# Kernel tuning notes

Hardware: AMD Instinct MI355X
Metric: run time of the kernel (lower is better)

Reference implementation:

```python
"""Hybrid bidirectional encoder trunk: 2 layers of Hymba-style parallel head groups.

Each layer: RMSNorm -> one combined input projection whose columns are split among
three token mixers that all read the same normalised input:
  A) multi-head latent attention (low-rank q / kv compression, decoupled rotary key)
  B) LongNet dilated sliding-window attention, mixture of (window, dilation) patterns
     (128,1), (512,4), (2048,16) combined by softmax denominators
  C) grouped-query attention with per-head q/k RMSNorm and 2-D axial rotary positions
Each mixer's output is RMS-normalised with its own gain, the three are concatenated
over head groups and sent through one output projection, then residual add.
Then RMSNorm -> SwiGLU FFN -> residual add. One final RMSNorm.

Input  x: (BATCH, SEQ, D_MODEL) float32
Output  : (BATCH, SEQ, D_MODEL)
"""
import jax, jax.numpy as jnp
from jax import lax

D_MODEL = 2048
BATCH = 4
SEQ = 4096
DEPTH = 2

HEAD_DIM = 128
ROPE_THETA = 10000.0
GRID_W = 64
Q_BLOCK = 128
EPS = 1e-6
NEG = -1e30

A_HEADS = 4
A_Q_RANK = 512
A_KV_RANK = 512
A_NOPE = 128
A_ROPE = 64
A_V = 128
B_HEADS = 6
B_PATTERNS = ((128, 1), (512, 4), (2048, 16))
B_BLOCK = 64
C_HEADS = 6
C_KV_HEADS = 2
C_GROUP = C_HEADS // C_KV_HEADS

A_WIDTH = A_HEADS * A_V
B_WIDTH = B_HEADS * HEAD_DIM
C_WIDTH = C_HEADS * HEAD_DIM
MIX_WIDTH = A_WIDTH + B_WIDTH + C_WIDTH

IN_A = A_Q_RANK + A_KV_RANK + A_ROPE
IN_B = 3 * B_WIDTH
IN_C = C_WIDTH + 2 * C_KV_HEADS * HEAD_DIM
IN_WIDTH = IN_A + IN_B + IN_C

D_FF = -(-8 * D_MODEL // (3 * 256)) * 256


def rms_norm(x, g):
    xf = x.astype(jnp.float32)
    y = xf * lax.rsqrt(jnp.mean(xf * xf, axis=-1, keepdims=True) + EPS)
    return (y * g.astype(jnp.float32)).astype(x.dtype)


def rope_angles(pos, dim):
    inv = ROPE_THETA ** (-jnp.arange(0, dim, 2, dtype=jnp.float32) / dim)
    return pos.astype(jnp.float32)[:, None] * inv[None, :]


def apply_rope(x, ang):
    cos = jnp.cos(ang)[:, None, :]
    sin = jnp.sin(ang)[:, None, :]
    x1, x2 = jnp.split(x.astype(jnp.float32), 2, axis=-1)
    out = jnp.concatenate([x1 * cos - x2 * sin, x2 * cos + x1 * sin], axis=-1)
    return out.astype(x.dtype)


def dense_block_attention(q, k, v, scale):
    B, S, Hkv, G, Dk = q.shape
    nb = S // Q_BLOCK
    qb = jnp.moveaxis(q.reshape(B, nb, Q_BLOCK, Hkv, G, Dk), 1, 0)

    def attend(qblk):
        s = jnp.einsum('bqhgd,bkhd->bhgqk', qblk, k, preferred_element_type=jnp.float32) * scale
        p = jax.nn.softmax(s, axis=-1).astype(v.dtype)
        return jnp.einsum('bhgqk,bkhd->bqhgd', p, v)

    o = lax.map(attend, qb)
    return jnp.moveaxis(o, 0, 1).reshape(B, S, Hkv, G, v.shape[-1])


def dilated_pattern(q, k, v, window, dilation):
    B, S, H, D = q.shape
    half = window // (2 * dilation)
    L = S // dilation
    nb = -(-L // B_BLOCK)
    Lp = nb * B_BLOCK

    def to_res(t):
        return jnp.moveaxis(t.reshape(B, L, dilation, H, D), 2, 1)

    qr = jnp.pad(to_res(q), ((0, 0), (0, 0), (0, Lp - L), (0, 0), (0, 0)))
    kpad = ((0, 0), (0, 0), (B_BLOCK, Lp - L + B_BLOCK), (0, 0), (0, 0))
    kr = jnp.pad(to_res(k), kpad).reshape(B, dilation, nb + 2, B_BLOCK, H, D)
    vr = jnp.pad(to_res(v), kpad).reshape(B, dilation, nb + 2, B_BLOCK, H, D)
    qb = qr.reshape(B, dilation, nb, B_BLOCK, H, D)
    kb = jnp.concatenate([kr[:, :, :-2], kr[:, :, 1:-1], kr[:, :, 2:]], axis=3)
    vb = jnp.concatenate([vr[:, :, :-2], vr[:, :, 1:-1], vr[:, :, 2:]], axis=3)

    qi = jnp.arange(nb)[:, None] * B_BLOCK + jnp.arange(B_BLOCK)[None, :]
    kj = jnp.arange(nb)[:, None] * B_BLOCK - B_BLOCK + jnp.arange(3 * B_BLOCK)[None, :]
    rel = kj[:, None, :] - qi[:, :, None]
    mask = (jnp.abs(rel) <= half) & (kj[:, None, :] >= 0) & (kj[:, None, :] < L)

    s = jnp.einsum('brnqhd,brnkhd->brnhqk', qb, kb, preferred_element_type=jnp.float32) * (D ** -0.5)
    s = jnp.where(mask[:, None, :, :], s, NEG)
    m = jnp.max(s, axis=-1, keepdims=True)
    e = jnp.exp(s - m)
    den = jnp.sum(e, axis=-1)
    o = jnp.einsum('brnhqk,brnkhd->brnqhd', e.astype(v.dtype), vb, preferred_element_type=jnp.float32)
    o = o / jnp.moveaxis(den, -1, -2)[..., None]
    lse = jnp.moveaxis(m[..., 0] + jnp.log(den), -1, -2)

    def from_res(t):
        t = t.reshape((B, dilation, Lp) + t.shape[4:])[:, :, :L]
        return jnp.moveaxis(t, 1, 2).reshape((B, S) + t.shape[3:])

    return from_res(o), from_res(lse)


def mixer_mla(pa, q_norm, w_uq, kv_norm, w_ukv, ang_a):
    B, S, _ = pa.shape
    c_q, c_kv, k_rope = jnp.split(pa, [A_Q_RANK, A_Q_RANK + A_KV_RANK], axis=-1)
    q = (rms_norm(c_q, q_norm) @ w_uq).reshape(B, S, A_HEADS, A_NOPE + A_ROPE)
    q_nope, q_rope = jnp.split(q, [A_NOPE], axis=-1)
    q_rope = apply_rope(q_rope, ang_a)
    k_rope = apply_rope(k_rope[:, :, None, :], ang_a)
    kv = (rms_norm(c_kv, kv_norm) @ w_ukv).reshape(B, S, A_HEADS, A_NOPE + A_V)
    k_nope, v = jnp.split(kv, [A_NOPE], axis=-1)
    q_full = jnp.concatenate([q_nope, q_rope], axis=-1)[:, :, :, None, :]
    k_full = jnp.concatenate([k_nope, jnp.broadcast_to(k_rope, (B, S, A_HEADS, A_ROPE))], axis=-1)
    o = dense_block_attention(q_full, k_full, v, (A_NOPE + A_ROPE) ** -0.5)
    return o.reshape(B, S, A_WIDTH)


def mixer_dilated(pb, ang_1d):
    B, S, _ = pb.shape
    q, k, v = [t.reshape(B, S, B_HEADS, HEAD_DIM) for t in jnp.split(pb, 3, axis=-1)]
    q = apply_rope(q, ang_1d)
    k = apply_rope(k, ang_1d)
    outs, lses = [], []
    for window, dilation in B_PATTERNS:
        o, lse = dilated_pattern(q, k, v, window, dilation)
        outs.append(o)
        lses.append(lse)
    w = jax.nn.softmax(jnp.stack(lses, axis=0), axis=0)
    o = jnp.sum(w[..., None] * jnp.stack(outs, axis=0), axis=0)
    return o.astype(pb.dtype).reshape(B, S, B_WIDTH)


def mixer_axial_gqa(pc, q_norm, k_norm, ang_row, ang_col):
    B, S, _ = pc.shape
    q, k, v = jnp.split(pc, [C_WIDTH, C_WIDTH + C_KV_HEADS * HEAD_DIM], axis=-1)
    q = rms_norm(q.reshape(B, S, C_HEADS, HEAD_DIM), q_norm)
    k = rms_norm(k.reshape(B, S, C_KV_HEADS, HEAD_DIM), k_norm)
    v = v.reshape(B, S, C_KV_HEADS, HEAD_DIM)
    hd = HEAD_DIM // 2

    def axial(t):
        return jnp.concatenate([apply_rope(t[..., :hd], ang_row), apply_rope(t[..., hd:], ang_col)], axis=-1)

    q = axial(q).reshape(B, S, C_KV_HEADS, C_GROUP, HEAD_DIM)
    k = axial(k)
    o = dense_block_attention(q, k, v, HEAD_DIM ** -0.5)
    return o.reshape(B, S, C_WIDTH)


def setup_inputs(seed: int = 0) -> dict:
    key = jax.random.key(seed)
    ks = jax.random.split(key, 20)
    f32 = jnp.float32

    def nrm(k, shape, scale):
        return jax.random.normal(k, shape, f32) * scale

    def gain(k, shape):
        return 1.0 + 0.02 * jax.random.normal(k, shape, f32)

    return {
        "x": jax.random.normal(ks[0], (BATCH, SEQ, D_MODEL), f32),
        "attn_norm": gain(ks[1], (DEPTH, D_MODEL)),
        "w_in": nrm(ks[2], (DEPTH, D_MODEL, IN_WIDTH), D_MODEL ** -0.5),
        "a_q_norm": gain(ks[3], (DEPTH, A_Q_RANK)),
        "a_w_uq": nrm(ks[4], (DEPTH, A_Q_RANK, A_HEADS * (A_NOPE + A_ROPE)), A_Q_RANK ** -0.5),
        "a_kv_norm": gain(ks[5], (DEPTH, A_KV_RANK)),
        "a_w_ukv": nrm(ks[6], (DEPTH, A_KV_RANK, A_HEADS * (A_NOPE + A_V)), A_KV_RANK ** -0.5),
        "c_q_norm": gain(ks[7], (DEPTH, HEAD_DIM)),
        "c_k_norm": gain(ks[8], (DEPTH, HEAD_DIM)),
        "out_norm": gain(ks[9], (DEPTH, MIX_WIDTH)),
        "w_out": nrm(ks[10], (DEPTH, MIX_WIDTH, D_MODEL), MIX_WIDTH ** -0.5),
        "ffn_norm": gain(ks[11], (DEPTH, D_MODEL)),
        "w_gate": nrm(ks[12], (DEPTH, D_MODEL, D_FF), D_MODEL ** -0.5),
        "w_up": nrm(ks[13], (DEPTH, D_MODEL, D_FF), D_MODEL ** -0.5),
        "w_down": nrm(ks[14], (DEPTH, D_FF, D_MODEL), D_FF ** -0.5),
        "final_norm": gain(ks[15], (D_MODEL,)),
    }


def reference(x, attn_norm, w_in, a_q_norm, a_w_uq, a_kv_norm, a_w_ukv, c_q_norm, c_k_norm,
              out_norm, w_out, ffn_norm, w_gate, w_up, w_down, final_norm):
    B, S, _ = x.shape
    rows = S // GRID_W
    pos = jnp.arange(S, dtype=jnp.int32)
    row = jnp.repeat(jnp.arange(rows, dtype=jnp.int32), GRID_W)
    col = jnp.tile(jnp.arange(GRID_W, dtype=jnp.int32), rows)
    ang_1d = rope_angles(pos, HEAD_DIM)
    ang_a = rope_angles(pos, A_ROPE)
    ang_row = rope_angles(row, HEAD_DIM // 2)
    ang_col = rope_angles(col, HEAD_DIM // 2)

    for l in range(DEPTH):
        h = rms_norm(x, attn_norm[l])
        proj = jnp.einsum('bsd,de->bse', h, w_in[l])
        pa, pb, pc = jnp.split(proj, [IN_A, IN_A + IN_B], axis=-1)
        ya = mixer_mla(pa, a_q_norm[l], a_w_uq[l], a_kv_norm[l], a_w_ukv[l], ang_a)
        yb = mixer_dilated(pb, ang_1d)
        yc = mixer_axial_gqa(pc, c_q_norm[l], c_k_norm[l], ang_row, ang_col)
        g = out_norm[l]
        y = jnp.concatenate([
            rms_norm(ya, g[:A_WIDTH]),
            rms_norm(yb, g[A_WIDTH:A_WIDTH + B_WIDTH]),
            rms_norm(yc, g[A_WIDTH + B_WIDTH:]),
        ], axis=-1).astype(x.dtype)
        x = x + jnp.einsum('bse,ed->bsd', y, w_out[l])
        h = rms_norm(x, ffn_norm[l])
        ff = jax.nn.silu(h @ w_gate[l]) * (h @ w_up[l])
        x = x + ff @ w_down[l]
    return rms_norm(x, final_norm)
```

## Files before the change

### kernel.hip

```cpp
#include <hip/hip_runtime.h>
#include <hip/hip_cooperative_groups.h>
#include <cstdio>
#include <cstdint>
namespace cg = cooperative_groups;

#ifndef PROBE_ATT
#define PROBE_ATT 0
#endif
#ifndef PROBE_GEMM
#define PROBE_GEMM 0
#endif
#ifndef PROBE_ELEM
#define PROBE_ELEM 0
#endif
#ifndef MK_SINGLE
#define MK_SINGLE 1
#endif

#define LAS __attribute__((address_space(3)))
typedef unsigned short bf16_t;
typedef short bf16x8 __attribute__((ext_vector_type(8)));
typedef short s16x4 __attribute__((ext_vector_type(4)));
typedef float f32x4 __attribute__((ext_vector_type(4)));
typedef float f32x2 __attribute__((ext_vector_type(2)));
// ... 433 lines not shown
}
__device__ __forceinline__ int v_st(int k, int c) { const int kk = (k & ~0xC) | ((k & 4) << 1) | ((k & 8) >> 1); return ((kk >> 3) * 4 + (c >> 5)) * 512 + ((kk & 7) * 32 + (c & 31)) * 2; }
__device__ __forceinline__ int v_rd_base(int lane) { return ((lane & 3) << 3) | (((lane >> 2) & 3) << 6) | (((lane >> 4) & 1) << 5) | (((lane >> 5) & 1) << 8); }
constexpr int v_rd_off(int d0, int ks, int half) { return d0 * 512 + ks * 4096 + half * 2048; }
template <int OFF> __device__ __forceinline__ s16x4 tr_read(int vb) {
    s16x4 r; asm volatile("ds_read_b64_tr_b16 %0, %1 offset:%2" : "=&v"(r) : "v"(vb), "i"(OFF) : "memory"); return r;
}
template <int D0> __device__ __forceinline__ void pv_one(f32x16& od, int vb, bf16x8 pa0, bf16x8 pa1, bf16x8 pa2, bf16x8 pa3) {
    const s16x4 l0 = tr_read<v_rd_off(D0, 0, 0)>(vb), h0 = tr_read<v_rd_off(D0, 0, 1)>(vb), l1 = tr_read<v_rd_off(D0, 1, 0)>(vb), h1 = tr_read<v_rd_off(D0, 1, 1)>(vb);
    const s16x4 l2 = tr_read<v_rd_off(D0, 2, 0)>(vb), h2 = tr_read<v_rd_off(D0, 2, 1)>(vb), l3 = tr_read<v_rd_off(D0, 3, 0)>(vb), h3 = tr_read<v_rd_off(D0, 3, 1)>(vb);
    asm volatile("s_waitcnt lgkmcnt(0)" ::: "memory"); SBAR();
#define PKV(L, H) (bf16x8){L[0], L[1], L[2], L[3], H[0], H[1], H[2], H[3]}
    od = __builtin_amdgcn_mfma_f32_32x32x16_bf16(pa0, PKV(l0, h0), od, 0, 0, 0);
    od = __builtin_amdgcn_mfma_f32_32x32x16_bf16(pa1, PKV(l1, h1), od, 0, 0, 0);
    od = __builtin_amdgcn_mfma_f32_32x32x16_bf16(pa2, PKV(l2, h2), od, 0, 0, 0);
    od = __builtin_amdgcn_mfma_f32_32x32x16_bf16(pa3, PKV(l3, h3), od, 0, 0, 0);
#undef PKV
}
__device__ __forceinline__ void pv_d0(f32x16* o, int vb, bf16x8 pa0, bf16x8 pa1, bf16x8 pa2, bf16x8 pa3) {
    pv_one<0>(o[0], vb, pa0, pa1, pa2, pa3); pv_one<1>(o[1], vb, pa0, pa1, pa2, pa3); pv_one<2>(o[2], vb, pa0, pa1, pa2, pa3); pv_one<3>(o[3], vb, pa0, pa1, pa2, pa3);
}

template <int DK, bool MASK, int SDEPTH>
__device__ __forceinline__ void attn_unit(const bf16_t* __restrict__ Qb, const int ldq, const bf16_t* __restrict__ Kh, const int ldk, const bf16_t* __restrict__ Vh, const int ldv,
                                          bf16_t* __restrict__ Ob, const int ldo, const int NT, const float scale, LAS char* lds, const f32x2* __restrict__ ropeA, const int qpos0, const int dq0, const int tid, u64* __restrict__ yss) {
    constexpr int RB = DK * 2, SHM_V = KVBLK * 128 * 2, SHM_K = KVBLK * RB;
    const int wid = tid >> 6, lane = tid & 63, r32 = lane & 31, hi = lane >> 5;
    LAS char* V_lds = lds; LAS char* K_lds = lds + 2 * SHM_V;
    const float C = scale * 1.4426950408889634f;
    const float thr = MASK ? THR * 1.4426950408889634f : THR / scale;
    float m_reg = -1e30f, l_reg = 0; f32x16 o[4] = {}; bf16x8 qr[(DK == 192) ? 6 : 8];
    const unsigned qoff = 2 * SHM_V + 2 * SHM_K + 2048 + wid * 6144 + lane * 16;
    int kb[4];
#pragma unroll
    for (int k = 0; k < 4; ++k) kb[k] = r32 * RB + ((hi ^ (r32 & 1)) << 4) + ((k ^ ((r32 & 7) >> 1)) << 5);
    int tq = tid; asm volatile("" : "+v"(tq));
    const bf16_t* Qw = Qb + (size_t)(unsigned)(((tq >> 6) * QBLK + (tq & 31)) * ldq + ((tq >> 5) & 1) * 8);
    constexpr int NQR = (DK == 192) ? 6 : 8;
#pragma unroll
    for (int d0 = 0; d0 < NQR; ++d0) qr[d0] = *(const bf16x8*)(Qw + d0 * 16);
    if constexpr (DK == 192) {
        *(LAS bf16x8*)(lds + qoff) = *(const bf16x8*)(Qw + 6 * 16); *(LAS bf16x8*)(lds + qoff + 1024) = *(const bf16x8*)(Qw + 7 * 16);
        const f32x2* rp = ropeA + (size_t)(unsigned)((qpos0 + (tq >> 6) * QBLK + (tq & 31)) * 32 + ((tq >> 5) & 1) * 8);
#pragma unroll
        for (int dd = 0; dd < 2; ++dd) {
            bf16x8 x1 = *(const bf16x8*)(Qw + (8 + dd) * 16), x2 = *(const bf16x8*)(Qw + (10 + dd) * 16);
#pragma unroll
            for (int e = 0; e < 8; ++e) { const f32x2 cs = rp[dd * 16 + e]; const float a = bf2f((unsigned short)x1[e]), b = bf2f((unsigned short)x2[e]);
                x1[e] = (short)f2bf(a * cs.x - b * cs.y); x2[e] = (short)f2bf(b * cs.x + a * cs.y); }
            *(LAS bf16x8*)(lds + qoff + (2 + dd) * 1024) = x1; *(LAS bf16x8*)(lds + qoff + (4 + dd) * 1024) = x2;
        }
        asm volatile("s_waitcnt lgkmcnt(0)" ::: "memory");
    }
    const int sr = tid >> 4, sc = (tid & 15) * 8, vst0 = v_st(sr, sc); constexpr int vst1d = 8192;
    const int kst0 = sr * RB + ((sc * 2) ^ ((sr & 7) << 4));
    const int kr2 = tid >> 3, kc2 = 128 + (tid & 7) * 8, kst2 = kr2 * RB + ((kc2 * 2) ^ ((kr2 & 7) << 4));
    const int vb0 = (int)(uintptr_t)V_lds + v_rd_base(lane);
    bf16x8 vs0[SDEPTH], vs1[SDEPTH], ks0[SDEPTH], ks1[SDEPTH], ks2[SDEPTH];
    const unsigned voV0 = (unsigned)(sr * ldv + sc) * 2u, voK0 = (unsigned)(sr * ldk + sc) * 2u, voK2 = (unsigned)(kr2 * ldk + kc2) * 2u;
#define SLOAD(i, k0) do { const char* Vt = (const char*)Vh + (size_t)(k0) * (size_t)(ldv * 2); const char* Kt = (const char*)Kh + (size_t)(k0) * (size_t)(ldk * 2); \
    vs0[i] = *(const bf16x8*)(Vt + (size_t)voV0); vs1[i] = *(const bf16x8*)(Vt + (size_t)(ldv * 64) + (size_t)voV0); \
    ks0[i] = *(const bf16x8*)(Kt + (size_t)voK0); ks1[i] = *(const bf16x8*)(Kt + (size_t)(ldk * 64) + (size_t)voK0); \
    if constexpr (DK == 192) ks2[i] = *(const bf16x8*)(Kt + (size_t)voK2); } while (0)
#define SWRITE(b, i) do { *(LAS bf16x8*)(V_lds + (b) * SHM_V + vst0) = vs0[i]; *(LAS bf16x8*)(V_lds + (b) * SHM_V + vst1d + vst0) = vs1[i]; \
    *(LAS bf16x8*)(K_lds + (b) * SHM_K + kst0) = ks0[i]; *(LAS bf16x8*)(K_lds + (b) * SHM_K + 32 * RB + kst0) = ks1[i]; \
    if constexpr (DK == 192) *(LAS bf16x8*)(K_lds + (b) * SHM_K + kst2) = ks2[i]; } while (0)
#define SWAIT() do { if constexpr (SDEPTH == 2) { if constexpr (DK == 192) asm volatile("s_waitcnt vmcnt(5)" ::: "memory"); else asm volatile("s_waitcnt vmcnt(4)" ::: "memory"); } \
    else asm volatile("s_waitcnt vmcnt(0)" ::: "memory"); } while (0)
#define RESC(a) do { if (__any((a) < 1.f)) { int t3 = tid; asm volatile("" : "+v"(t3)); LAS float* al3 = (LAS float*)(lds + 2 * SHM_V + 2 * SHM_K) + (t3 >> 6) * 64 + 32; \
    if (((t3 >> 5) & 1) == 0) al3[t3 & 31] = (a); asm volatile("s_waitcnt lgkmcnt(0)" ::: "memory"); const LAS float* ar3 = al3 + 4 * ((t3 >> 5) & 1); \
    _Pragma("unroll") for (int d = 0; d < 4; ++d) _Pragma("unroll") for (int r = 0; r < 16; ++r) o[d][r] *= ar3[(r & 3) + 8 * (r >> 2)]; } } while (0)
    f32x16 pA0, pA1, pB0, pB1; float mnA, mnB, alA, alB; bf16x8 pa0, pa1, pa2, pa3;
    const int dw0 = dq0 - __builtin_amdgcn_readfirstlane(wid) * QBLK;
    const int db0 = dq0 + 4 * hi - (wid * QBLK + r32);
    constexpr int SE = 0, SO = SDEPTH - 1;
    SLOAD(SE, 0); asm volatile("s_waitcnt vmcnt(0)" ::: "memory"); SWRITE(0, SE); __syncthreads();
    qkt<DK>(pA0, pA1, K_lds, qr, kb, hi, lds, qoff); partialSM<MASK>(pA0, pA1, m_reg, mnA, alA, C, thr, db0, dw0);
    SLOAD(SO, KVBLK); if constexpr (SDEPTH == 2) { if (2 < NT) SLOAD(SE, 2 * KVBLK); }
    SWAIT(); SWRITE(1, SO); __syncthreads();
    for (int j = 1; j + 1 < NT; j += 2) {
        SBAR(); qkt<DK>(pB0, pB1, K_lds + SHM_K, qr, kb, hi, lds, qoff);
        finishSM(pA0, pA1, alA, l_reg, pa0, pa1, pa2, pa3); SBAR();
        SLOAD(SO, (j + SDEPTH) * KVBLK); SBAR();
        pv_d0(o, vb0, pa0, pa1, pa2, pa3); partialSM<MASK>(pB0, pB1, m_reg, mnB, alB, C, thr, db0 + j * KVBLK, dw0 + j * KVBLK);
        __syncthreads(); SWAIT(); SWRITE(0, SE);
        RESC(alB); __syncthreads();
        SBAR(); qkt<DK>(pA0, pA1, K_lds, qr, kb, hi, lds, qoff);
        finishSM(pB0, pB1, alB, l_reg, pa0, pa1, pa2, pa3); SBAR();
        if (SDEPTH == 1 || j + 3 < NT) SLOAD(SE, (j + 1 + SDEPTH) * KVBLK); SBAR();
        pv_d0(o, vb0 + SHM_V, pa0, pa1, pa2, pa3); partialSM<MASK>(pA0, pA1, m_reg, mnA, alA, C, thr, db0 + (j + 1) * KVBLK, dw0 + (j + 1) * KVBLK);
        __syncthreads(); SWAIT(); SWRITE(1, SO);
        RESC(alA); __syncthreads();
    }
    SBAR(); qkt<DK>(pB0, pB1, K_lds + SHM_K, qr, kb, hi, lds, qoff);
    finishSM(pA0, pA1, alA, l_reg, pa0, pa1, pa2, pa3); SBAR();
    pv_d0(o, vb0, pa0, pa1, pa2, pa3); partialSM<MASK>(pB0, pB1, m_reg, mnB, alB, C, thr, db0 + (NT - 1) * KVBLK, dw0 + (NT - 1) * KVBLK);
    __syncthreads(); RESC(alB);
    finishSM(pB0, pB1, alB, l_reg, pa0, pa1, pa2, pa3); SBAR();
    pv_d0(o, vb0 + SHM_V, pa0, pa1, pa2, pa3);
    int to = tid; asm volatile("" : "+v"(to));
    { LAS float* li3 = (LAS float*)(lds + 2 * SHM_V + 2 * SHM_K) + (to >> 6) * 64;
      if (((to >> 5) & 1) == 0) li3[to & 31] = l_reg; asm volatile("s_waitcnt lgkmcnt(0)" ::: "memory"); }
    float rli[16];
    { const LAS float* lr3 = (const LAS float*)(lds + 2 * SHM_V + 2 * SHM_K) + (to >> 6) * 64 + 4 * ((to >> 5) & 1);
#pragma unroll
      for (int r = 0; r < 16; ++r) rli[r] = __builtin_amdgcn_rcpf(lr3[(r & 3) + 8 * (r >> 2)]); }
    const unsigned ooff = (unsigned)((((to >> 6) * QBLK + 4 * ((to >> 5) & 1)) * ldo + (to & 31)) * 2);
    float sq[16];
#pragma unroll
    for (int r = 0; r < 16; ++r) { sq[r] = 0.f;
#pragma unroll
        for (int d0 = 0; d0 < 4; ++d0) { const float v = o[d0][r] * rli[r]; sq[r] += v * v;
            *(bf16_t*)((char*)Ob + (size_t)(ooff + (unsigned)((((r & 3) + 8 * (r >> 2)) * ldo + d0 * 32) * 2))) = f2bf(v); } }
#pragma unroll
    for (int r = 0; r < 16; ++r) {
#pragma unroll
        for (int x = 1; x < 32; x <<= 1) sq[r] += __builtin_bit_cast(float, __builtin_amdgcn_ds_bpermute(((to & 63) ^ x) << 2, __builtin_bit_cast(int, sq[r])));
        if ((to & 31) == r) fx_add(yss + (size_t)((to >> 6) * QBLK + 4 * ((to >> 5) & 1) + (r & 3) + 8 * (r >> 2)) * 4, sq[r]); }
#undef SLOAD
#undef SWRITE
#undef SWAIT
#undef RESC
}
}

struct TrJob { const float* W; bf16_t* WT; const float* gain; int N, Kd, mode, item; };
__device__ __forceinline__ void tr_load(const TrJob& j, int lane, f32x4 (&v)[8]) {
    const int nblk = j.N / 32, kb = j.item / nblk, nb = j.item % nblk, k0 = 64 * kb, n0 = 32 * nb;
    const float* p = j.W + (size_t)(k0 + (lane >> 3)) * j.N + n0 + 4 * (lane & 7);
#pragma unroll
    for (int i = 0; i < 8; ++i) v[i] = *(const f32x4*)(p + (size_t)(8 * i) * j.N);
}
__device__ __forceinline__ void tr_write(LAS float* scr, int lane, const f32x4 (&v)[8]) {
#pragma unroll
    for (int i = 0; i < 8; ++i) { LAS float* d = scr + (8 * i + (lane >> 3)) * 33 + 4 * (lane & 7); d[0] = v[i].x; d[1] = v[i].y; d[2] = v[i].z; d[3] = v[i].w; }
}
__device__ __forceinline__ void tr_store(const TrJob& j, LAS float* scr, int lane) {
    const int nblk = j.N / 32, kb = j.item / nblk, nb = j.item % nblk, k0 = 64 * kb, n0 = 32 * nb;
    const int rb = (j.mode == 0) ? n0 : (256 * (n0 >> 7) + (n0 & 127) + (j.mode == 2 ? 128 : 0));
    const int c = lane & 7;
    f32x4 g0 = {1.f, 1.f, 1.f, 1.f}, g1 = g0;
    if (j.gain) { g0 = *(const f32x4*)(j.gain + k0 + 8 * c); g1 = *(const f32x4*)(j.gain + k0 + 8 * c + 4); }
    asm volatile("s_waitcnt lgkmcnt(0)" ::: "memory");
#pragma unroll
    for (int jj = 0; jj < 4; ++jj) { const int n = (lane >> 3) + 8 * jj; const LAS float* s = scr + (8 * c) * 33 + n;
        u32x4 o; o.x = cvt_pk_bf16(s[0 * 33] * g0.x, s[1 * 33] * g0.y); o.y = cvt_pk_bf16(s[2 * 33] * g0.z, s[3 * 33] * g0.w);
        o.z = cvt_pk_bf16(s[4 * 33] * g1.x, s[5 * 33] * g1.y); o.w = cvt_pk_bf16(s[6 * 33] * g1.z, s[7 * 33] * g1.w);
        *(u32x4*)(j.WT + (size_t)(rb + n) * j.Kd + k0 + 8 * c) = o; }
    asm volatile("s_waitcnt lgkmcnt(0)" ::: "memory");
}

struct Args { const float* in[16]; float* out; unsigned char* ws; int ph_lo, ph_hi; };

__device__ __forceinline__ void ph_prologue(const Args& a, LAS unsigned char* lds, int gw, int NGW, int lane, int wave) {
    LAS float* scr = (LAS float*)(lds + wave * 16384);
    unsigned char* ws = a.ws;
    constexpr int I_IN = 32 * 146, I_UQ = 8 * 24, I_UKV = 8 * 32, I_OUT = 32 * 64, I_G = 32 * 176, I_DN = 88 * 64;
    constexpr int I_LAYER = I_IN + I_UQ + I_UKV + I_OUT + 2 * I_G + I_DN;
    auto job = [&](int it) -> TrJob {
        const int l = it / I_LAYER; int r = it % I_LAYER; unsigned char* wl = ws + WS_W + (size_t)l * W_LAYER; TrJob j;
        if (r < I_IN) { j = TrJob{a.in[2] + (size_t)l * DM * INW, (bf16_t*)(wl + W_IN), a.in[1] + l * DM, INW, DM, 0, r}; return j; } r -= I_IN;
        if (r < I_UQ) { j = TrJob{a.in[4] + (size_t)l * 512 * 768, (bf16_t*)(wl + W_UQ), a.in[3] + l * 512, 768, 512, 0, r}; return j; } r -= I_UQ;
        if (r < I_UKV) { j = TrJob{a.in[6] + (size_t)l * 512 * 1024, (bf16_t*)(wl + W_UKV), a.in[5] + l * 512, 1024, 512, 0, r}; return j; } r -= I_UKV;
        if (r < I_OUT) { j = TrJob{a.in[10] + (size_t)l * DM * DM, (bf16_t*)(wl + W_OUT), a.in[9] + l * DM, DM, DM, 0, r}; return j; } r -= I_OUT;
        if (r < I_G) { j = TrJob{a.in[12] + (size_t)l * DM * DFF, (bf16_t*)(wl + W_GU), a.in[11] + l * DM, DFF, DM, 1, r}; return j; } r -= I_G;
        if (r < I_G) { j = TrJob{a.in[13] + (size_t)l * DM * DFF, (bf16_t*)(wl + W_GU), a.in[11] + l * DM, DFF, DM, 2, r}; return j; } r -= I_G;
        j = TrJob{a.in[14] + (size_t)l * DFF * DM, (bf16_t*)(wl + W_DN), nullptr, DM, DFF, 0, r}; return j;
    };
    { f32x4 v[8]; int it = gw; TrJob cur = job(it < 2 * I_LAYER ? it : 0);
      if (it < 2 * I_LAYER) tr_load(cur, lane, v);
      while (it < 2 * I_LAYER) {
          const int nit = it + NGW;
          tr_write(scr, lane, v);
          TrJob nxt = cur;
          if (nit < 2 * I_LAYER) { nxt = job(nit); tr_load(nxt, lane, v); }
          tr_store(cur, scr, lane);
          cur = nxt; it = nit;
      } }
    const int gt = gw * 64 + lane, NGT = NGW * 64;
    for (int l = 0; l < 2; ++l) { u32x4* z = (u32x4*)(ws + WS_W + (size_t)l * W_LAYER + W_IN + (size_t)INW * DM * 2);
        for (int i = gt; i < (INP - INW) * DM * 2 / 16; i += NGT) z[i] = (u32x4){0u, 0u, 0u, 0u}; }
    { u64* rss = (u64*)(ws + WS_CTL + RSS_OFF); bf16_t* XB = (bf16_t*)(ws + WS_XN);
      for (int i = gt; i < 3 * T; i += NGT) rss[T + i] = 0ull;
      { u64* yz = (u64*)(ws + WS_CTL + YSS_OFF); for (int i = gt; i < 2 * T * 4; i += NGT) yz[i] = 0ull; }
      { u64* cz = (u64*)(ws + WS_CTL + CSS_OFF); for (int i = gt; i < 2 * T * 2; i += NGT) cz[i] = 0ull; }
      for (int m = gw; m < T; m += NGW) {
          const f32x4* xr = (const f32x4*)(a.in[0] + (size_t)m * DM) + lane; u32x2* o = (u32x2*)(XB + (size_t)m * DM) + lane; float sq = 0.f;
#pragma unroll
          for (int j = 0; j < 8; ++j) { const f32x4 v = xr[64 * j]; sq += (v.x * v.x + v.y * v.y) + (v.z * v.z + v.w * v.w);
              u32x2 w; w.x = cvt_pk_bf16(v.x, v.y); w.y = cvt_pk_bf16(v.z, v.w); o[64 * j] = w; }
          sq = wave_sum(sq, lane); if (lane == 0) rss[m] = (u64)(sq * FXS + 0.5f); } }
    f32x2* ra = (f32x2*)(ws + WS_ROPEA); f32x2* r1 = (f32x2*)(ws + WS_ROPE1);
    for (int i = gt; i < 4096 * 32 + 4096 * 64; i += NGT) {
        int pos, fi; float inv; f32x2* dst;
        if (i < 4096 * 32) { pos = i >> 5; fi = i & 31; inv = __builtin_amdgcn_exp2f(-(float)(2 * fi) * (13.287712379549449f / 64.f)); dst = ra + i; }
        else { const int j = i - 4096 * 32; pos = j >> 6; fi = j & 63; inv = __builtin_amdgcn_exp2f(-(float)(2 * fi) * (13.287712379549449f / 128.f)); dst = r1 + j; }
        const float ang = (float)pos * inv;
        const double rev = (double)ang * 0.15915494309189535; const float fr = (float)(rev - __builtin_rint(rev));
        *dst = (f32x2){__builtin_amdgcn_cosf(fr), __builtin_amdgcn_sinf(fr)};
    }
}

__device__ __forceinline__ void ph_norm_bf16(const float* x, const float* g, bf16_t* out, int gw, int NGW, int lane) {
    for (int m = gw; m < T; m += NGW) {
        const f32x4* xr = (const f32x4*)(x + (size_t)m * DM) + lane; f32x4 v[8]; float s = 0.f;
#pragma unroll
        for (int j = 0; j < 8; ++j) { v[j] = xr[64 * j]; s += (v[j].x * v[j].x + v[j].y * v[j].y) + (v[j].z * v[j].z + v[j].w * v[j].w); }
        const float rs = 1.0f / sqrtf(wave_sum(s, lane) * (1.f / DM) + EPS);
        u32x2* o = (u32x2*)(out + (size_t)m * DM) + lane;
#pragma unroll
        for (int j = 0; j < 8; ++j) { const f32x4 gg = ((const f32x4*)g)[lane + 64 * j]; u32x2 w; w.x = cvt_pk_bf16(v[j].x * rs * gg.x, v[j].y * rs * gg.y); w.y = cvt_pk_bf16(v[j].z * rs * gg.z, v[j].w * rs * gg.w); o[64 * j] = w; }
    }
}
__device__ __forceinline__ void unpack8(const u32x4 w, float (&x)[8]) { x[0] = bflo(w.x); x[1] = bfhi(w.x); x[2] = bflo(w.y); x[3] = bfhi(w.y); x[4] = bflo(w.z); x[5] = bfhi(w.z); x[6] = bflo(w.w); x[7] = bfhi(w.w); }
__device__ __forceinline__ u32x4 pack8(const float (&x)[8]) { u32x4 o; o.x = cvt_pk_bf16(x[0], x[1]); o.y = cvt_pk_bf16(x[2], x[3]); o.z = cvt_pk_bf16(x[4], x[5]); o.w = cvt_pk_bf16(x[6], x[7]); return o; }
__device__ __forceinline__ void ph_final(const bf16_t* xb, float* out, const float* g, int gw, int NGW, int lane) {
    for (int m0 = gw; m0 < T; m0 += 2 * NGW) {
        float v[2][4][8]; float s[2] = {0.f, 0.f};
#pragma unroll
        for (int rr = 0; rr < 2; ++rr) { const int mr = (m0 + rr * NGW < T) ? m0 + rr * NGW : m0; const u32x4* xr = (const u32x4*)(xb + (size_t)mr * DM) + lane;
#pragma unroll
            for (int j = 0; j < 4; ++j) { unpack8(xr[64 * j], v[rr][j]);
#pragma unroll
                for (int e = 0; e < 8; ++e) s[rr] += v[rr][j][e] * v[rr][j][e]; } }
#pragma unroll
        for (int rr = 0; rr < 2; ++rr) { if (m0 + rr * NGW >= T) continue; f32x4* o = (f32x4*)(out + (size_t)(m0 + rr * NGW) * DM) + 2 * lane;
            const float rs = 1.0f / sqrtf(wave_sum(s[rr], lane) * (1.f / DM) + EPS);
#pragma unroll
            for (int j = 0; j < 4; ++j) { const f32x4 g0 = ((const f32x4*)g)[2 * (lane + 64 * j)], g1 = ((const f32x4*)g)[2 * (lane + 64 * j) + 1];
                o[128 * j] = (f32x4){v[rr][j][0] * rs * g0.x, v[rr][j][1] * rs * g0.y, v[rr][j][2] * rs * g0.z, v[rr][j][3] * rs * g0.w};
                o[128 * j + 1] = (f32x4){v[rr][j][4] * rs * g1.x, v[rr][j][5] * rs * g1.y, v[rr][j][6] * rs * g1.z, v[rr][j][7] * rs * g1.w}; } }
    }
}
__device__ __forceinline__ void ph_prep(const Args& a, int l, int gw, int NGW, int lane) {
    bf16_t* PROJ = (bf16_t*)(a.ws + WS_BIG); bf16_t* KA = (bf16_t*)(a.ws + WS_KA);
    const f32x2* ra = (const f32x2*)(a.ws + WS_ROPEA); const f32x2* r1 = (const f32x2*)(a.ws + WS_ROPE1);
    const float* gq = a.in[3] + l * 512; const float* gkv = a.in[5] + l * 512; const float* cqn = a.in[7] + l * 128; const float* ckn = a.in[8] + l * 128;
    const int j8 = lane & 7, hd = lane >> 3;
    for (int m0 = gw; m0 < T; m0 += 2 * NGW) {
#pragma unroll
      for (int rr = 0; rr < 2; ++rr) { const int m = m0 + rr * NGW; if (m >= T) continue;
        bf16_t* P = PROJ + (size_t)m * INP; const int s = m & (SEQ - 1);
        if (lane < 4) {
            float x1[8], x2[8]; unpack8(*(const u32x4*)(P + PA_KR + 8 * lane), x1); unpack8(*(const u32x4*)(P + PA_KR + 32 + 8 * lane), x2);
            const f32x4* cp = (const f32x4*)(ra + s * 32 + 8 * lane);
#pragma unroll
            for (int e2 = 0; e2 < 4; ++e2) { const f32x4 cs = cp[e2];
                const float a0 = x1[2 * e2], b0 = x2[2 * e2], a1 = x1[2 * e2 + 1], b1 = x2[2 * e2 + 1];
                x1[2 * e2] = a0 * cs.x - b0 * cs.y; x2[2 * e2] = b0 * cs.x + a0 * cs.y; x1[2 * e2 + 1] = a1 * cs.z - b1 * cs.w; x2[2 * e2 + 1] = b1 * cs.z + a1 * cs.w; }
            const u32x4 y1 = pack8(x1), y2 = pack8(x2); bf16_t* kp = KA + (size_t)m * 768 + 128 + 8 * lane;
#pragma unroll
            for (int h = 0; h < 4; ++h) { *(u32x4*)(kp + h * 192) = y1; *(u32x4*)(kp + h * 192 + 32) = y2; }
        }
        { const f32x4* cp = (const f32x4*)(r1 + s * 64 + 8 * j8); const f32x4 c0 = cp[0], c1 = cp[1], c2 = cp[2], c3 = cp[3];
#pragma unroll
          for (int pass = 0; pass < 2; ++pass) { const int head = 8 * pass + hd;
              if (head < 12) { bf16_t* hp = P + PB_Q + head * 128 + 8 * j8; float x1[8], x2[8]; unpack8(*(const u32x4*)hp, x1); unpack8(*(const u32x4*)(hp + 64), x2);
                  const float cc[8] = {c0.x, c0.z, c1.x, c1.z, c2.x, c2.z, c3.x, c3.z}, sn[8] = {c0.y, c0.w, c1.y, c1.w, c2.y, c2.w, c3.y, c3.w};
#pragma unroll
                  for (int e = 0; e < 8; ++e) { const float p = x1[e], q = x2[e]; x1[e] = p * cc[e] - q * sn[e]; x2[e] = q * cc[e] + p * sn[e]; }
                  *(u32x4*)hp = pack8(x1); *(u32x4*)(hp + 64) = pack8(x2); } } }
        { const int half = j8 >> 2, jj = j8 & 3; bf16_t* hp = P + PC_Q + hd * 128 + 64 * half + 8 * jj;
          float x1[8], x2[8]; unpack8(*(const u32x4*)hp, x1); unpack8(*(const u32x4*)(hp + 32), x2);
          const f32x4* cp = (const f32x4*)(ra + (half ? (s & 63) : (s >> 6)) * 32 + 8 * jj); const f32x4 c0 = cp[0], c1 = cp[1], c2 = cp[2], c3 = cp[3];
          const float* g = (hd < 6 ? cqn : ckn) + 64 * half + 8 * jj; const f32x4 ga = *(const f32x4*)g, gb = *(const f32x4*)(g + 4), gc = *(const f32x4*)(g + 32), gd = *(const f32x4*)(g + 36);
          float ss = 0.f;
#pragma unroll
          for (int e = 0; e < 8; ++e) ss += x1[e] * x1[e] + x2[e] * x2[e];
          ss += __builtin_bit_cast(float, __builtin_amdgcn_ds_bpermute((lane ^ 1) << 2, __builtin_bit_cast(int, ss)));
          ss += __builtin_bit_cast(float, __builtin_amdgcn_ds_bpermute((lane ^ 2) << 2, __builtin_bit_cast(int, ss)));
          ss += __builtin_bit_cast(float, __builtin_amdgcn_ds_bpermute((lane ^ 4) << 2, __builtin_bit_cast(int, ss)));
          const float rs = 1.0f / sqrtf(ss * (1.f / 128.f) + EPS);
          const float g1[8] = {ga.x, ga.y, ga.z, ga.w, gb.x, gb.y, gb.z, gb.w}, g2[8] = {gc.x, gc.y, gc.z, gc.w, gd.x, gd.y, gd.z, gd.w};
          const float cc[8] = {c0.x, c0.z, c1.x, c1.z, c2.x, c2.z, c3.x, c3.z}, sn[8] = {c0.y, c0.w, c1.y, c1.w, c2.y, c2.w, c3.y, c3.w};
#pragma unroll
          for (int e = 0; e < 8; ++e) { const float p = x1[e] * rs * g1[e], q = x2[e] * rs * g2[e]; x1[e] = p * cc[e] - q * sn[e]; x2[e] = q * cc[e] + p * sn[e]; }
          *(u32x4*)hp = pack8(x1); *(u32x4*)(hp + 32) = pack8(x2); }
      }
    }
}
__device__ __forceinline__ void ph_ynorm(bf16_t* Y, const float* g, int gw, int NGW, int lane) {
    for (int m = gw; m < T; m += NGW) {
        u32x4* p = (u32x4*)(Y + (size_t)m * DM) + lane; float x[4][8]; float sa = 0.f, sb = 0.f, sc = 0.f;
#pragma unroll
        for (int j = 0; j < 4; ++j) { const u32x4 w = p[64 * j];
            x[j][0] = bflo(w.x); x[j][1] = bfhi(w.x); x[j][2] = bflo(w.y); x[j][3] = bfhi(w.y); x[j][4] = bflo(w.z); x[j][5] = bfhi(w.z); x[j][6] = bflo(w.w); x[j][7] = bfhi(w.w);
            float ss = 0.f;
#pragma unroll
            for (int e = 0; e < 8; ++e) ss += x[j][e] * x[j][e];
            if (j == 0) sa += ss; else if (j == 1) sb += ss; else if (j == 2) { if (lane < 32) sb += ss; else sc += ss; } else sc += ss; }
        const float ra_ = 1.0f / sqrtf(wave_sum(sa, lane) * (1.f / 512.f) + EPS), rb_ = 1.0f / sqrtf(wave_sum(sb, lane) * (1.f / 768.f) + EPS), rc_ = 1.0f / sqrtf(wave_sum(sc, lane) * (1.f / 768.f) + EPS);
#pragma unroll
        for (int j = 0; j < 4; ++j) { const float rs = (j == 0) ? ra_ : (j == 1) ? rb_ : (j == 2) ? (lane < 32 ? rb_ : rc_) : rc_;
            const float* gp = g + (lane + 64 * j) * 8; const f32x4 g0 = *(const f32x4*)gp, g1 = *(const f32x4*)(gp + 4);
            u32x4 o; o.x = cvt_pk_bf16(x[j][0] * rs * g0.x, x[j][1] * rs * g0.y); o.y = cvt_pk_bf16(x[j][2] * rs * g0.z, x[j][3] * rs * g0.w);
            o.z = cvt_pk_bf16(x[j][4] * rs * g1.x, x[j][5] * rs * g1.y); o.w = cvt_pk_bf16(x[j][6] * rs * g1.z, x[j][7] * rs * g1.w);
            p[64 * j] = o; }
    }
}

#if defined(__HIP_DEVICE_COMPILE__)
__device__ __forceinline__ void ph_attention(const __attribute__((address_space(4))) Args* ap, int l, LAS unsigned char* lds, const int rep) {
    volatile LAS int* slot = (volatile LAS int*)(lds + LDS_SLOT);
#if !defined(NO_ATT_A)
    for (;;) {
        asm volatile("" : "+s"(ap));
        unsigned char* ws = ap->ws;
        const bf16_t* QA = (const bf16_t*)(ws + WS_QA); const bf16_t* KA = (const bf16_t*)(ws + WS_KA);
        const bf16_t* VA = (const bf16_t*)(ws + WS_VA); bf16_t* Y = (bf16_t*)(ws + WS_XN); const f32x2* ra = (const f32x2*)(ws + WS_ROPEA);
        if (threadIdx.x == 0) *slot = (int)__hip_atomic_fetch_add((unsigned*)(ws + WS_CTL) + 64 * (1 + l + 4 * rep), 1u, __ATOMIC_RELAXED, __HIP_MEMORY_SCOPE_AGENT);
        __syncthreads(); const int u = __builtin_amdgcn_readfirstlane(*slot); __syncthreads();
        if (u >= 256) break;
        int tid = threadIdx.x; asm volatile("" : "+v"(tid));
        const int b = u >> 6, h = (u >> 4) & 3, qb = u & 15; const size_t row = (size_t)b * SEQ + qb * 256;
        att::attn_unit<192, false, 1>(QA + row * 768 + h * 192, 768, KA + (size_t)b * SEQ * 768 + h * 192, 768, VA + (size_t)b * SEQ * 512 + h * 128, 512,
                                      Y + row * DM + h * 128, DM, SEQ / 64, 0.07216878364870322f, (LAS char*)lds, ra, qb * 256, 0, tid, (u64*)(ws + WS_CTL + YSS_OFF) + ((size_t)l * T + row) * 4 + 0);
    }
#endif
    for (;;) {
        asm volatile("" : "+s"(ap));
        unsigned char* ws = ap->ws;
        const bf16_t* PROJ = (const bf16_t*)(ws + WS_BIG); bf16_t* Y = (bf16_t*)(ws + WS_XN);
        if (threadIdx.x == 0) *slot = (int)__hip_atomic_fetch_add((unsigned*)(ws + WS_CTL) + 64 * (3 + l + 4 * rep), 1u, __ATOMIC_RELAXED, __HIP_MEMORY_SCOPE_AGENT);
        __syncthreads(); const int v = __builtin_amdgcn_readfirstlane(*slot); __syncthreads();
        if (v >= 768) break;
        int tid = threadIdx.x; asm volatile("" : "+v"(tid));
#if !defined(NO_ATT_C)
        if (v < 384) { const int b = v / 96, h = (v >> 4) % 6, qb = v & 15, kvh = h / 3; const size_t row = (size_t)b * SEQ + qb * 256;
            att::attn_unit<128, false, 1>(PROJ + row * INP + PC_Q + h * 128, INP, PROJ + (size_t)b * SEQ * INP + PC_K + kvh * 128, INP, PROJ + (size_t)b * SEQ * INP + PC_V + kvh * 128, INP,
                                          Y + row * DM + 1280 + h * 128, DM, SEQ / 64, 0.08838834764831845f, (LAS char*)lds, nullptr, 0, 0, tid, (u64*)(ws + WS_CTL + YSS_OFF) + ((size_t)l * T + row) * 4 + 2);
        } else
#endif
#if !defined(NO_ATT_B)
        { const int w = v - 384, b = w / 96, h = (w >> 4) % 6, qb = w & 15; const size_t row = (size_t)b * SEQ + qb * 256;
            const int q0 = qb * 256, lo = q0 - 1024 < 0 ? 0 : q0 - 1024, hi_ = q0 + 1280 > SEQ ? SEQ : q0 + 1280;
            att::attn_unit<128, true, 1>(PROJ + row * INP + PB_Q + h * 128, INP, PROJ + ((size_t)b * SEQ + lo) * INP + PB_K + h * 128, INP, PROJ + ((size_t)b * SEQ + lo) * INP + PB_V + h * 128, INP,
                                         Y + row * DM + 512 + h * 128, DM, (hi_ - lo) / 64, 0.08838834764831845f, (LAS char*)lds, nullptr, 0, lo - q0, tid, (u64*)(ws + WS_CTL + YSS_OFF) + ((size_t)l * T + row) * 4 + 1);
        }
#endif
        {}
    }
}

#endif
#if defined(__HIP_DEVICE_COMPILE__)
typedef const __attribute__((address_space(4))) Args* ArgsP;
template <int PH, int REP = 0>
__device__ __forceinline__ void run_phase(ArgsP ap, LAS unsigned char* lds) {
    asm volatile("" : "+s"(ap));
    const Args a = *ap;
    int tid = threadIdx.x, bid = blockIdx.x, G = gridDim.x; asm volatile("" : "+v"(tid)); asm volatile("" : "+s"(bid), "+s"(G));
    const int lane = tid & 63, wave = __builtin_amdgcn_readfirstlane(tid >> 6);
    const int gw = bid * NWAVES + wave, NGW = G * NWAVES;
    unsigned char* ws = a.ws;
    bf16_t* XN = (bf16_t*)(ws + WS_XN); bf16_t* BIG = (bf16_t*)(ws + WS_BIG); bf16_t* XB2 = (bf16_t*)(ws + WS_QA); u64* rss = (u64*)(ws + WS_CTL + RSS_OFF);
    if constexpr (PH == 0) ph_prologue(a, lds, gw, NGW, lane, wave);
    else if constexpr (PH == NPH - 1) ph_final(XN, a.out, a.in[15], gw, NGW, lane);
    else {
        constexpr int l = (PH - 1) / 6, sp = (PH - 1) % 6; unsigned char* wl = ws + WS_W + (size_t)l * W_LAYER;
        bf16_t* R1 = (bf16_t*)a.out;
        u64* css = (u64*)(ws + WS_CTL + CSS_OFF) + (size_t)l * T * 2;
        if constexpr (sp == 0) { pg8::Gemm g{(l == 0) ? XN : R1, (const bf16_t*)(wl + W_IN), DM, DM}; pg8::StaticOrder S; S.init(T, INP, G, bid);
            pg8::EpiBf E{BIG, nullptr, INP, 0, rss + (2 * l) * T, 1, 1.f / 2048.f, css}; pg8::gemm_phase(lds, g, S, E, tid); }
        else if constexpr (sp == 1) {
            { pg8::Gemm g{BIG + PA_CQ, (const bf16_t*)(wl + W_UQ), INP, 512}; pg8::StaticOrder S; S.init(T, 768, G, bid);
              pg8::EpiBf E{(bf16_t*)(ws + WS_QA), nullptr, 768, 0, css, 2, 1.f / 512.f, nullptr}; pg8::gemm_phase(lds, g, S, E, tid); }
            { pg8::Gemm g{BIG + PA_CKV, (const bf16_t*)(wl + W_UKV), INP, 512}; pg8::StaticOrder S; S.init(T, 1024, G, bid);
              pg8::EpiBf E{(bf16_t*)(ws + WS_KA), (bf16_t*)(ws + WS_VA), 0, 1, css + 1, 2, 1.f / 512.f, nullptr}; pg8::gemm_phase(lds, g, S, E, tid); }
            ph_prep(a, l, gw, NGW, lane);
        }
        else if constexpr (sp == 2) ph_attention(ap, l, lds, REP);
        else if constexpr (sp == 3) { pg8::Gemm g{XN, (const bf16_t*)(wl + W_OUT), DM, DM}; pg8::StaticOrder S; S.init(T, DM, G, bid);
            pg8::EpiRes E{(l == 0) ? a.in[0] : nullptr, (l == 0) ? nullptr : R1, nullptr, XB2, DM, rss + (2 * l + 1) * T, (const u64*)(ws + WS_CTL + YSS_OFF) + (size_t)l * T * 4}; pg8::gemm_phase(lds, g, S, E, tid); }
        else if constexpr (sp == 4) { pg8::Gemm g{XB2, (const bf16_t*)(wl + W_GU), DM, DM}; pg8::StaticOrder S; S.init(T, 2 * DFF, G, bid);
            pg8::EpiBf E{BIG, nullptr, DFF, 2, rss + (2 * l + 1) * T, 1, 1.f / 2048.f, nullptr}; pg8::gemm_phase(lds, g, S, E, tid); }
        else { pg8::Gemm g{BIG, (const bf16_t*)(wl + W_DN), DFF, DFF}; pg8::StaticOrder S; S.init(T, DM, G, bid);
            pg8::EpiRes E{nullptr, XB2, nullptr, (l == 0) ? R1 : XN, DM, (l == 0) ? rss + 2 * T : nullptr, nullptr}; pg8::gemm_phase(lds, g, S, E, tid); }
    }
}

#endif
__global__ void __launch_bounds__(NWAVES * 64, 2) mega_fwd(Args a_unused) {
#if defined(__HIP_DEVICE_COMPILE__)
    extern __shared__ __attribute__((aligned(16))) unsigned char lds_raw[];
    LAS unsigned char* lds = (LAS unsigned char*)lds_raw;
    ArgsP ap = (ArgsP)__builtin_amdgcn_kernarg_segment_ptr();
    const int ph_lo = ap->ph_lo, ph_hi = ap->ph_hi;
    XcdBarrier xbar; xbar.bar = (unsigned*)(ap->ws + WS_CTL) + 4096; xbar.x = 0; xbar.st = (volatile LAS unsigned*)(lds + LDS_SLOT + 16);
    if (ph_hi - ph_lo > 1) {
        if (threadIdx.x < 2) xbar.st[threadIdx.x] = 0u;
        __syncthreads();
        xbar = xcd_barrier_post(xbar.bar, xbar.st);
    }
#define GRID_BAR() do { xcd_barrier(xbar); } while (0)
#define RUN_AGAIN(PH) do { if (ph_lo <= (PH) && (PH) + 1 < ph_hi) { run_phase<PH, 1>(ap, lds); GRID_BAR(); } } while (0)
#define RUN_PHASE(PH) do { if (ph_lo <= (PH) && (PH) < ph_hi) { run_phase<PH>(ap, lds); if ((PH) + 1 < ph_hi) { if (ph_lo < 0) { __syncthreads(); cg::this_grid().sync(); } else GRID_BAR(); } } } while (0)
#define PA(PH) do { if (PROBE_ATT) RUN_AGAIN(PH); } while (0)
#define PG(PH) do { if (PROBE_GEMM) RUN_AGAIN(PH); } while (0)
#define PE(PH) do { if (PROBE_ELEM) RUN_AGAIN(PH); } while (0)
    RUN_PHASE(0); PE(0); RUN_PHASE(1); RUN_PHASE(2); RUN_PHASE(3); PA(3); RUN_PHASE(4); RUN_PHASE(5); PG(5); RUN_PHASE(6);
    RUN_PHASE(7); RUN_PHASE(8); RUN_PHASE(9); PA(9); RUN_PHASE(10); RUN_PHASE(11); PG(11); RUN_PHASE(12); RUN_PHASE(13);
#undef RUN_PHASE
#endif
}

extern "C" void kernel_launch(void* const* d_in, const int* in_sizes, int n_in, void* d_out, int out_size, void* d_ws, size_t ws_size, hipStream_t stream) {
    static int grid = 0;
    if (grid == 0) {
        if (n_in != 16 || out_size != T * DM || ws_size < WS_END) { fprintf(stderr, "kernel_launch: unexpected shapes n_in %d out %d ws %zu (need %zu)\n", n_in, out_size, ws_size, (size_t)WS_END); grid = -1; return; }
        int dev = 0, cus = 0, per_cu = 0;
        hipGetDevice(&dev); hipDeviceGetAttribute(&cus, hipDeviceAttributeMultiprocessorCount, dev);
        if (hipFuncSetAttribute((const void*)mega_fwd, hipFuncAttributeMaxDynamicSharedMemorySize, LDS_BYTES) != hipSuccess) { fprintf(stderr, "kernel_launch: hipFuncSetAttribute failed\n"); grid = -1; return; }
        hipOccupancyMaxActiveBlocksPerMultiprocessor(&per_cu, (const void*)mega_fwd, NWAVES * 64, LDS_BYTES);
        (void)hipGetLastError();
        if (per_cu < 1) per_cu = 1;
        grid = cus * 1;
    }
    if (grid < 0) return;
    hipMemsetAsync((char*)d_ws + WS_CTL, 0, 32768, stream);
    Args a{};
    for (int i = 0; i < 16; ++i) a.in[i] = (const float*)d_in[i];
    a.out = (float*)d_out; a.ws = (unsigned char*)d_ws;
#if MK_SINGLE
    a.ph_lo = 0; a.ph_hi = NPH;
    void* args[] = {&a};
    hipError_t e = hipLaunchCooperativeKernel((const void*)mega_fwd, dim3(grid), dim3(NWAVES * 64), args, LDS_BYTES, stream);
    if (e != hipSuccess) fprintf(stderr, "cooperative launch failed: %s (grid %d)\n", hipGetErrorString(e), grid);
#else
    for (int ph = 0; ph < NPH; ++ph) { a.ph_lo = ph; a.ph_hi = ph + 1;
        hipLaunchKernelGGL(mega_fwd, dim3(grid), dim3(NWAVES * 64), LDS_BYTES, stream, a); }
#endif
}
```

Baseline: 4.404 ms.

## Defer later weight transposes into attention phases as dynamically scheduled work

```diff
diff --git a/kernel.hip b/kernel.hip
--- a/kernel.hip
+++ b/kernel.hip
@@ -609,28 +609,34 @@
 
 struct Args { const float* in[16]; float* out; unsigned char* ws; int ph_lo, ph_hi; };
 
+constexpr int I_IN = 32 * 146, I_UQ = 8 * 24, I_UKV = 8 * 32, I_OUT = 32 * 64, I_G = 32 * 176, I_DN = 88 * 64;
+constexpr int I_LAYER = I_IN + I_UQ + I_UKV + I_OUT + 2 * I_G + I_DN;
+constexpr int TR_P0 = I_IN + I_UQ + I_UKV + I_OUT, TR_P1 = I_LAYER + I_IN + I_UQ + I_UKV;
+template <class ArgsT>
+__device__ __forceinline__ TrJob tr_job(const ArgsT& a, unsigned char* ws, int it) {
+    const int l = it / I_LAYER; int r = it % I_LAYER; unsigned char* wl = ws + WS_W + (size_t)l * W_LAYER;
+    const float* W; bf16_t* WT; const float* gain; int N, Kd, mode = 0;
+    const float *p1 = a.in[1], *p2 = a.in[2], *p3 = a.in[3], *p4 = a.in[4], *p5 = a.in[5], *p6 = a.in[6], *p9 = a.in[9], *p10 = a.in[10], *p11 = a.in[11], *p12 = a.in[12], *p13 = a.in[13], *p14 = a.in[14];
+    asm volatile("" : "+s"(p1), "+s"(p2), "+s"(p3), "+s"(p4), "+s"(p5), "+s"(p6)); asm volatile("" : "+s"(p9), "+s"(p10), "+s"(p11), "+s"(p12), "+s"(p13), "+s"(p14));
+    if (r < I_IN) { W = p2 + (size_t)l * DM * INW; WT = (bf16_t*)(wl + W_IN); gain = p1 + l * DM; N = INW; Kd = DM; }
+    else if ((r -= I_IN) < I_UQ) { W = p4 + (size_t)l * 512 * 768; WT = (bf16_t*)(wl + W_UQ); gain = p3 + l * 512; N = 768; Kd = 512; }
+    else if ((r -= I_UQ) < I_UKV) { W = p6 + (size_t)l * 512 * 1024; WT = (bf16_t*)(wl + W_UKV); gain = p5 + l * 512; N = 1024; Kd = 512; }
+    else if ((r -= I_UKV) < I_OUT) { W = p10 + (size_t)l * DM * DM; WT = (bf16_t*)(wl + W_OUT); gain = p9 + l * DM; N = DM; Kd = DM; }
+    else if ((r -= I_OUT) < I_G) { W = p12 + (size_t)l * DM * DFF; WT = (bf16_t*)(wl + W_GU); gain = p11 + l * DM; N = DFF; Kd = DM; mode = 1; }
+    else if ((r -= I_G) < I_G) { W = p13 + (size_t)l * DM * DFF; WT = (bf16_t*)(wl + W_GU); gain = p11 + l * DM; N = DFF; Kd = DM; mode = 2; }
+    else { r -= I_G; W = p14 + (size_t)l * DFF * DM; WT = (bf16_t*)(wl + W_DN); gain = nullptr; N = DM; Kd = DFF; }
+    TrJob j; j.W = W; j.WT = WT; j.gain = gain; j.N = N; j.Kd = Kd; j.mode = mode; j.item = r; return j;
+}
 __device__ __forceinline__ void ph_prologue(const Args& a, LAS unsigned char* lds, int gw, int NGW, int lane, int wave) {
     LAS float* scr = (LAS float*)(lds + wave * 16384);
     unsigned char* ws = a.ws;
-    constexpr int I_IN = 32 * 146, I_UQ = 8 * 24, I_UKV = 8 * 32, I_OUT = 32 * 64, I_G = 32 * 176, I_DN = 88 * 64;
-    constexpr int I_LAYER = I_IN + I_UQ + I_UKV + I_OUT + 2 * I_G + I_DN;
-    auto job = [&](int it) -> TrJob {
-        const int l = it / I_LAYER; int r = it % I_LAYER; unsigned char* wl = ws + WS_W + (size_t)l * W_LAYER; TrJob j;
-        if (r < I_IN) { j = TrJob{a.in[2] + (size_t)l * DM * INW, (bf16_t*)(wl + W_IN), a.in[1] + l * DM, INW, DM, 0, r}; return j; } r -= I_IN;
-        if (r < I_UQ) { j = TrJob{a.in[4] + (size_t)l * 512 * 768, (bf16_t*)(wl + W_UQ), a.in[3] + l * 512, 768, 512, 0, r}; return j; } r -= I_UQ;
-        if (r < I_UKV) { j = TrJob{a.in[6] + (size_t)l * 512 * 1024, (bf16_t*)(wl + W_UKV), a.in[5] + l * 512, 1024, 512, 0, r}; return j; } r -= I_UKV;
-        if (r < I_OUT) { j = TrJob{a.in[10] + (size_t)l * DM * DM, (bf16_t*)(wl + W_OUT), a.in[9] + l * DM, DM, DM, 0, r}; return j; } r -= I_OUT;
-        if (r < I_G) { j = TrJob{a.in[12] + (size_t)l * DM * DFF, (bf16_t*)(wl + W_GU), a.in[11] + l * DM, DFF, DM, 1, r}; return j; } r -= I_G;
-        if (r < I_G) { j = TrJob{a.in[13] + (size_t)l * DM * DFF, (bf16_t*)(wl + W_GU), a.in[11] + l * DM, DFF, DM, 2, r}; return j; } r -= I_G;
-        j = TrJob{a.in[14] + (size_t)l * DFF * DM, (bf16_t*)(wl + W_DN), nullptr, DM, DFF, 0, r}; return j;
-    };
-    { f32x4 v[8]; int it = gw; TrJob cur = job(it < 2 * I_LAYER ? it : 0);
-      if (it < 2 * I_LAYER) tr_load(cur, lane, v);
-      while (it < 2 * I_LAYER) {
+    { f32x4 v[8]; int it = gw; TrJob cur = tr_job(a, ws, it < TR_P0 ? it : 0);
+      if (it < TR_P0) tr_load(cur, lane, v);
+      while (it < TR_P0) {
           const int nit = it + NGW;
           tr_write(scr, lane, v);
           TrJob nxt = cur;
-          if (nit < 2 * I_LAYER) { nxt = job(nit); tr_load(nxt, lane, v); }
+          if (nit < TR_P0) { nxt = tr_job(a, ws, nit); tr_load(nxt, lane, v); }
           tr_store(cur, scr, lane);
           cur = nxt; it = nit;
       } }
@@ -797,6 +803,21 @@
 #endif
         {}
     }
+    { const int it0 = (l == 0) ? TR_P0 : TR_P1, it1 = (l == 0) ? TR_P1 : 2 * I_LAYER, nun = (it1 - it0) / 8;
+      for (;;) {
+        asm volatile("" : "+s"(ap));
+        unsigned char* ws = ap->ws;
+        if (threadIdx.x == 0) *slot = (int)__hip_atomic_fetch_add((unsigned*)(ws + WS_CTL) + 64 * (9 + l + 2 * rep), 1u, __ATOMIC_RELAXED, __HIP_MEMORY_SCOPE_AGENT);
+        __syncthreads(); const int c = __builtin_amdgcn_readfirstlane(*slot); __syncthreads();
+        if (c >= nun) break;
+        int tid = threadIdx.x; asm volatile("" : "+v"(tid));
+        const int lane = tid & 63, wave = __builtin_amdgcn_readfirstlane(tid >> 6);
+        const Args a = *ap;
+        const TrJob j = tr_job(a, ws, it0 + 8 * c + wave);
+        f32x4 v[8]; tr_load(j, lane, v);
+        LAS float* scr = (LAS float*)(lds + wave * 16384);
+        tr_write(scr, lane, v); tr_store(j, scr, lane);
+      } }
 }
 
 #endif
@@ -851,7 +872,7 @@
     }
 #define GRID_BAR() do { xcd_barrier(xbar); } while (0)
 #define RUN_AGAIN(PH) do { if (ph_lo <= (PH) && (PH) + 1 < ph_hi) { run_phase<PH, 1>(ap, lds); GRID_BAR(); } } while (0)
-#define RUN_PHASE(PH) do { if (ph_lo <= (PH) && (PH) < ph_hi) { run_phase<PH>(ap, lds); if ((PH) + 1 < ph_hi) { if (ph_lo < 0) { __syncthreads(); cg::this_grid().sync(); } else GRID_BAR(); } } } while (0)
+#define RUN_PHASE(PH) do { if (ph_lo <= (PH) && (PH) < ph_hi) { run_phase<PH>(ap, lds); if ((PH) + 1 < ph_hi) { if ((PH) == 0) { __syncthreads(); cg::this_grid().sync(); } else GRID_BAR(); } } } while (0)
 #define PA(PH) do { if (PROBE_ATT) RUN_AGAIN(PH); } while (0)
 #define PG(PH) do { if (PROBE_GEMM) RUN_AGAIN(PH); } while (0)
 #define PE(PH) do { if (PROBE_ELEM) RUN_AGAIN(PH); } while (0)
```

Result: no change. 4.377 ms (-0.6%).
